# Kernel optimization log

Measured on AMD Instinct MI355X. Metric: run time of the kernel, lower is better.

The kernel has to match this reference:

```python
import jax
import jax.numpy as jnp
from jax import lax
import numpy as np


D_MODEL = 1024
BATCH = 16
SEQ = 4096
DEPTH = 4

CHUNK = 64
N_META = 16
N_HEADS_A = 8
HEAD_DIM = 64
D_A = N_HEADS_A * HEAD_DIM
N_IDX_HEADS = 8
IDX_DIM = HEAD_DIM
TOPK_MAX = 256
POOL_WINDOWS = (2, 4, 8, 16)
N_POOL_GROUPS = len(POOL_WINDOWS)
D_B = D_MODEL // 2
POOL_GROUP_DIM = D_B // N_POOL_GROUPS
Q_BLOCK = 128
ROPE_THETA = 10000.0
EPS = 1e-6
NEG_INF = -1e30
IN_WIDTHS = (D_A, HEAD_DIM, HEAD_DIM, D_A, D_B, D_B, N_IDX_HEADS * IDX_DIM, IDX_DIM, N_IDX_HEADS, 2 * D_MODEL)
D_IN = sum(IN_WIDTHS)


def rms_norm(x, g):
    xf = x.astype(jnp.float32)
    y = xf * lax.rsqrt(jnp.mean(xf * xf, axis=-1, keepdims=True) + EPS)
    return (y * g.astype(jnp.float32)).astype(x.dtype)


def rope_tables(length, dim):
    inv_freq = 1.0 / (ROPE_THETA ** (jnp.arange(0, dim, 2, dtype=jnp.float32) / dim))
    ang = jnp.arange(length, dtype=jnp.float32)[:, None] * inv_freq[None, :]
    ang = jnp.concatenate([ang, ang], axis=-1)
    return jnp.cos(ang), jnp.sin(ang)


def apply_rope(x, cos, sin):
    half = x.shape[-1] // 2
    xf = x.astype(jnp.float32)
    rot = jnp.concatenate([-xf[..., half:], xf[..., :half]], axis=-1)
    return (xf * cos + rot * sin).astype(x.dtype)


def chunk_id(pos):
    return jnp.where(pos < N_META, 0, 1 + (pos - N_META) // CHUNK)


def indexer_sparse_attention(q, k, v, q_idx, k_idx, w_idx, k_top):
    B, T = q.shape[0], q.shape[1]
    n_blk = -(-T // Q_BLOCK)
    t_pad = n_blk * Q_BLOCK

    def to_blocks(a):
        a = jnp.pad(a, [(0, 0), (0, t_pad - T)] + [(0, 0)] * (a.ndim - 2))
        return jnp.moveaxis(a.reshape((B, n_blk, Q_BLOCK) + a.shape[2:]), 1, 0)

    key_chunk = chunk_id(jnp.arange(T))
    query_chunk = chunk_id(jnp.arange(t_pad)).reshape(n_blk, Q_BLOCK)
    k_idx_f = k_idx.astype(jnp.float32)
    idx_scale = (N_IDX_HEADS ** -0.5) * (IDX_DIM ** -0.5)
    attn_scale = HEAD_DIM ** -0.5
    gather = jax.vmap(lambda table, ids: table[ids])

    def one_block(args):
        qb, qib, wib, qcb = args
        s = jnp.einsum('bqhd,bkd->bqhk', qib.astype(jnp.float32), k_idx_f)
        score = jnp.einsum('bqhk,bqh->bqk', jax.nn.relu(s), wib.astype(jnp.float32) * idx_scale)
        visible = key_chunk[None, :] <= qcb[:, None]
        score = jnp.where(visible[None], score, NEG_INF)
        _, sel = lax.top_k(score, k_top)
        valid = key_chunk[sel] <= qcb[None, :, None]
        kg = gather(k, sel)
        vg = gather(v, sel)
        logits = jnp.einsum('bqhd,bqkd->bqhk', qb, kg).astype(jnp.float32) * attn_scale
        logits = jnp.where(valid[:, :, None, :], logits, NEG_INF)
        p = jax.nn.softmax(logits, axis=-1).astype(vg.dtype)
        return jnp.einsum('bqhk,bqkd->bqhd', p, vg)

    out = lax.map(one_block, (to_blocks(q), to_blocks(q_idx), to_blocks(w_idx), query_chunk))
    return jnp.moveaxis(out, 0, 1).reshape(B, t_pad, N_HEADS_A, HEAD_DIM)[:, :T]


def multiscale_pool(u, pool_w, pool_b, pool_s):
    B, T, C = u.shape
    G = POOL_GROUP_DIM
    uf = u.astype(jnp.float32)
    cs = jnp.concatenate([jnp.zeros((B, 1, C), jnp.float32), jnp.cumsum(uf, axis=1)], axis=1)
    t1 = jnp.arange(1, T + 1, dtype=jnp.float32)
    means = []
    for g, w in enumerate(POOL_WINDOWS):
        csg = cs[..., g * G:(g + 1) * G]
        lag = jnp.concatenate([jnp.zeros((B, w, G), jnp.float32), csg[:, :T + 1 - w]], axis=1)
        cnt = jnp.minimum(t1, float(w))
        means.append((csg[:, 1:] - lag[:, 1:]) / cnt[None, :, None])
    pooled = (jnp.concatenate(means, axis=-1) - uf).astype(u.dtype).reshape(B, T, N_POOL_GROUPS, G)
    mixed = jnp.einsum('btgc,gcd->btgd', pooled, pool_w) + pool_b.reshape(N_POOL_GROUPS, G)
    return mixed.reshape(B, T, C) * pool_s


def hybrid_layer(x, norm_g, w_in, qn_g, kn_g, pool_w, pool_b, pool_s, w_a, w_b, w_out, cos, sin, k_top):
    B, T, _ = x.shape
    h = rms_norm(x, norm_g)
    proj = jnp.einsum('btd,de->bte', h, w_in)
    q, k, v, gate_a, u_b, gate_b, q_idx, k_idx, w_idx, merge = jnp.split(
        proj, np.cumsum(IN_WIDTHS)[:-1].tolist(), axis=-1)
    cos_h, sin_h = cos[:, None, :], sin[:, None, :]
    q = apply_rope(rms_norm(q.reshape(B, T, N_HEADS_A, HEAD_DIM), qn_g), cos_h, sin_h)
    k = apply_rope(rms_norm(k, kn_g), cos, sin)
    q_idx = apply_rope(q_idx.reshape(B, T, N_IDX_HEADS, IDX_DIM), cos_h, sin_h)
    k_idx = apply_rope(k_idx, cos, sin)
    attn = indexer_sparse_attention(q, k, v, q_idx, k_idx, w_idx, k_top).reshape(B, T, D_A)
    y_a = jnp.einsum('bte,ed->btd', attn * jax.nn.silu(gate_a), w_a)
    pooled = multiscale_pool(u_b, pool_w, pool_b, pool_s)
    y_b = jnp.einsum('bte,ed->btd', pooled * jax.nn.silu(gate_b), w_b)
    g_a, g_b = jnp.split(jax.nn.sigmoid(merge), 2, axis=-1)
    return x + jnp.einsum('btd,de->bte', g_a * y_a + g_b * y_b, w_out)


def setup_inputs(seed: int = 0) -> dict:
    key = jax.random.key(seed)
    ks = jax.random.split(key, 12)

    def nrm(k, shape, scale):
        return scale * jax.random.normal(k, shape, jnp.float32)

    return {
        'x': nrm(ks[0], (BATCH, SEQ, D_MODEL), 1.0),
        'meta_tokens': nrm(ks[1], (N_META, D_MODEL), 1.0),
        'norm_gain': 1.0 + nrm(ks[2], (DEPTH, D_MODEL), 0.05),
        'w_in': nrm(ks[3], (DEPTH, D_MODEL, D_IN), D_MODEL ** -0.5),
        'q_norm_gain': 1.0 + nrm(ks[4], (DEPTH, HEAD_DIM), 0.05),
        'k_norm_gain': 1.0 + nrm(ks[5], (DEPTH, HEAD_DIM), 0.05),
        'pool_w': nrm(ks[6], (DEPTH, N_POOL_GROUPS, POOL_GROUP_DIM, POOL_GROUP_DIM), POOL_GROUP_DIM ** -0.5),
        'pool_b': nrm(ks[7], (DEPTH, D_B), 0.02),
        'pool_scale': 1.0 + nrm(ks[8], (DEPTH, D_B), 0.1),
        'w_branch_a': nrm(ks[9], (DEPTH, D_A, D_MODEL), D_A ** -0.5),
        'w_branch_b': nrm(ks[10], (DEPTH, D_B, D_MODEL), D_B ** -0.5),
        'w_out': nrm(ks[11], (DEPTH, D_MODEL, D_MODEL), D_MODEL ** -0.5),
    }


def reference(x, meta_tokens, norm_gain, w_in, q_norm_gain, k_norm_gain, pool_w, pool_b, pool_scale,
              w_branch_a, w_branch_b, w_out):
    B, S, _ = x.shape
    k_top = min(TOPK_MAX, S // 4)
    meta = jnp.broadcast_to(meta_tokens.astype(x.dtype)[None], (B, N_META, D_MODEL))
    h = jnp.concatenate([meta, x], axis=1)
    T = S + N_META
    cos, sin = rope_tables(T, HEAD_DIM)
    for l in range(DEPTH):
        h = hybrid_layer(h, norm_gain[l], w_in[l], q_norm_gain[l], k_norm_gain[l], pool_w[l], pool_b[l],
                         pool_scale[l], w_branch_a[l], w_branch_b[l], w_out[l], cos, sin, k_top)
    return h[:, N_META:]
```

## Files before the change

kernel.hip:

```cpp
#include <hip/hip_runtime.h>
#include <hip/hip_cooperative_groups.h>
#include <cstdio>
#include <cstdint>
namespace cg = cooperative_groups;

#ifndef PROBE_DOUBLE
#define PROBE_DOUBLE 0
#endif
#ifndef PER_PHASE_LAUNCH
#define PER_PHASE_LAUNCH 0
#endif

#define LAS __attribute__((address_space(3)))
#define GAS __attribute__((address_space(1)))
typedef _Float16 h16;
typedef _Float16 h16x8 __attribute__((ext_vector_type(8)));
typedef _Float16 h16x4 __attribute__((ext_vector_type(4)));
typedef _Float16 h16x2 __attribute__((ext_vector_type(2)));
typedef __fp16 fp16x4 __attribute__((__vector_size__(4 * sizeof(__fp16))));
typedef float f32x2 __attribute__((ext_vector_type(2)));
typedef float f32x4 __attribute__((ext_vector_type(4)));
typedef float f32x16 __attribute__((ext_vector_type(16)));
typedef unsigned u32x4 __attribute__((ext_vector_type(4)));
typedef unsigned u32x2 __attribute__((ext_vector_type(2)));
// ... 437 lines not shown
        const double rev = (double)ang * 0.15915494309189533577;
        const double fr = rev - __builtin_rint(rev);
        const float rf = (float)fr;
        f32x2 o; o.x = __builtin_amdgcn_cosf(rf); o.y = __builtin_amdgcn_sinf(rf);
        cs[i] = o;
    }
}

__device__ __forceinline__ void norm_phase(const Args& a, int l, int wave_s) {
    const int tid0 = otid(wave_s), bid = obid();
    const int wave = tid0 >> 6, lane = tid0 & 63;
    const int gw = bid * 8 + wave, NGW = gridDim.x * 8;
    const f32x4* gp = (const f32x4*)(a.norm_g + (size_t)l * DM) + lane;
    f32x4 gn[4];
#pragma unroll
    for (int j = 0; j < 4; ++j) gn[j] = gp[64 * j];
    h16* H = (h16*)(a.ws + WS_H);
    for (int row = gw; row < R; row += 2 * NGW) {
        const int row2 = row + NGW < R ? row + NGW : row;
        const f32x4* xr = (const f32x4*)xrow_src(a, l, row) + lane;
        const f32x4* xr2 = (const f32x4*)xrow_src(a, l, row2) + lane;
        f32x4 v[4], w[4]; float s = 0.f, s2 = 0.f;
#pragma unroll
        for (int j = 0; j < 4; ++j) { v[j] = xr[64 * j]; w[j] = xr2[64 * j]; }
#pragma unroll
        for (int j = 0; j < 4; ++j) { s += (v[j].x * v[j].x + v[j].y * v[j].y) + (v[j].z * v[j].z + v[j].w * v[j].w); s2 += (w[j].x * w[j].x + w[j].y * w[j].y) + (w[j].z * w[j].z + w[j].w * w[j].w); }
        const float rs = 1.0f / sqrtf(wave_sum(s) * (1.0f / DM) + EPS), rs2 = 1.0f / sqrtf(wave_sum(s2) * (1.0f / DM) + EPS);
        u32x2* o8 = (u32x2*)(H + (size_t)row * DM) + lane; u32x2* o82 = (u32x2*)(H + (size_t)row2 * DM) + lane;
#pragma unroll
        for (int j = 0; j < 4; ++j) { u32x2 o; o.x = pk2h(v[j].x * rs * gn[j].x, v[j].y * rs * gn[j].y); o.y = pk2h(v[j].z * rs * gn[j].z, v[j].w * rs * gn[j].w); o8[64 * j] = o; }
        if (row2 != row) {
#pragma unroll
            for (int j = 0; j < 4; ++j) { u32x2 o; o.x = pk2h(w[j].x * rs2 * gn[j].x, w[j].y * rs2 * gn[j].y); o.y = pk2h(w[j].z * rs2 * gn[j].z, w[j].w * rs2 * gn[j].w); o82[64 * j] = o; }
        }
    }
}

template <int W>
__device__ __forceinline__ void pool_stage(const h16* up, int t, LAS h16* dst) {
    const int cnt = (t + 1 < W) ? (t + 1) : W;
    float sum[16], u0[16];
#pragma unroll
    for (int jj = 0; jj < W; ++jj) {
        const bool ok = jj < cnt;
        const h16* p = up - (size_t)(ok ? jj : 0) * NP;
        const h16x8 v0 = *(const h16x8*)p, v1 = *(const h16x8*)(p + 8);
        if (jj == 0) {
#pragma unroll
            for (int e = 0; e < 8; ++e) { u0[e] = (float)v0[e]; u0[8 + e] = (float)v1[e]; sum[e] = u0[e]; sum[8 + e] = u0[8 + e]; }
        } else {
#pragma unroll
            for (int e = 0; e < 8; ++e) { sum[e] += ok ? (float)v0[e] : 0.f; sum[8 + e] += ok ? (float)v1[e] : 0.f; }
        }
    }
    const float ic = 1.0f / (float)cnt;
    u32x4 o0, o1;
    o0.x = pk2h(sum[0] * ic - u0[0], sum[1] * ic - u0[1]); o0.y = pk2h(sum[2] * ic - u0[2], sum[3] * ic - u0[3]);
    o0.z = pk2h(sum[4] * ic - u0[4], sum[5] * ic - u0[5]); o0.w = pk2h(sum[6] * ic - u0[6], sum[7] * ic - u0[7]);
    o1.x = pk2h(sum[8] * ic - u0[8], sum[9] * ic - u0[9]); o1.y = pk2h(sum[10] * ic - u0[10], sum[11] * ic - u0[11]);
    o1.z = pk2h(sum[12] * ic - u0[12], sum[13] * ic - u0[13]); o1.w = pk2h(sum[14] * ic - u0[14], sum[15] * ic - u0[15]);
    *(LAS u32x4*)dst = o0; *(LAS u32x4*)(dst + 8) = o1;
}
template <int W>
__device__ __forceinline__ void pool_loop(const Args& a, int l, LAS unsigned char* lds, int tid, int w, int Gg, int wave, int lane) {
    constexpr int g = W == 2 ? 0 : W == 4 ? 1 : W == 8 ? 2 : 3;
    const h16* PROJ = (const h16*)(a.ws + WS_PROJ);
    h16* BB = (h16*)(a.ws + WS_BB);
    LAS h16* PT0 = (LAS h16*)lds;
    const int fr = lane & 15, fq = lane >> 4, tok = tid >> 3, cseg = tid & 7;
    const int NIT = (R / 64) * 4, step = 4 * Gg;
    const h16* wp = (const h16*)(a.ws + WS_WP) + (size_t)l * 4 * 128 * 128 + ((size_t)g * 128 + 16 * wave + fr) * 128 + 8 * fq;
    h16x8 wf[4];
#pragma unroll
    for (int kk = 0; kk < 4; ++kk) wf[kk] = *(const h16x8*)(wp + 32 * kk);
    const int col = g * 128 + 16 * wave + 4 * fq;
    const f32x4 pb = *(const f32x4*)(a.pool_b + l * 512 + col), ps = *(const f32x4*)(a.pool_s + l * 512 + col);
    constexpr int WP = W < 8 ? W : 8;
    h16x8 v[2 * WP];
#define POOL_LOAD(item_) do { const int _row = ((item_) >> 2) * 64 + tok, _t = _row % T; const int _cnt = (_t + 1 < W) ? (_t + 1) : W; \
        const h16* _up = PROJ + (size_t)_row * NP + C_UB + g * 128 + cseg * 16; \
        _Pragma("unroll") for (int jj = 0; jj < WP; ++jj) { const h16* _p = _up - (size_t)(jj < _cnt ? jj : 0) * NP; v[2 * jj] = *(const h16x8*)_p; v[2 * jj + 1] = *(const h16x8*)(_p + 8); } } while (0)
#define POOL_SUM(item_, buf_) do { const int _row = ((item_) >> 2) * 64 + tok, _t = _row % T; const int _cnt = (_t + 1 < W) ? (_t + 1) : W; \
        float sum[16], u0[16]; \
        _Pragma("unroll") for (int e = 0; e < 8; ++e) { u0[e] = (float)v[0][e]; u0[8 + e] = (float)v[1][e]; sum[e] = u0[e]; sum[8 + e] = u0[8 + e]; } \
        _Pragma("unroll") for (int jj = 1; jj < WP; ++jj) { const bool ok = jj < _cnt; _Pragma("unroll") for (int e = 0; e < 8; ++e) { sum[e] += ok ? (float)v[2 * jj][e] : 0.f; sum[8 + e] += ok ? (float)v[2 * jj + 1][e] : 0.f; } } \
        if (W > WP) { const h16* _up = PROJ + (size_t)_row * NP + C_UB + g * 128 + cseg * 16; \
            _Pragma("unroll") for (int jj = WP; jj < W; ++jj) { const bool ok = jj < _cnt; const h16* _p = _up - (size_t)(ok ? jj : 0) * NP; const h16x8 w0 = *(const h16x8*)_p, w1 = *(const h16x8*)(_p + 8); \
                _Pragma("unroll") for (int e = 0; e < 8; ++e) { sum[e] += ok ? (float)w0[e] : 0.f; sum[8 + e] += ok ? (float)w1[e] : 0.f; } } } \
        const float ic = 1.0f / (float)_cnt; u32x4 o0, o1; \
        o0.x = pk2h(sum[0] * ic - u0[0], sum[1] * ic - u0[1]); o0.y = pk2h(sum[2] * ic - u0[2], sum[3] * ic - u0[3]); \
        o0.z = pk2h(sum[4] * ic - u0[4], sum[5] * ic - u0[5]); o0.w = pk2h(sum[6] * ic - u0[6], sum[7] * ic - u0[7]); \
        o1.x = pk2h(sum[8] * ic - u0[8], sum[9] * ic - u0[9]); o1.y = pk2h(sum[10] * ic - u0[10], sum[11] * ic - u0[11]); \
        o1.z = pk2h(sum[12] * ic - u0[12], sum[13] * ic - u0[13]); o1.w = pk2h(sum[14] * ic - u0[14], sum[15] * ic - u0[15]); \
        LAS h16* _dst = PT0 + (buf_) * (64 * 136) + tok * 136 + cseg * 16; *(LAS u32x4*)_dst = o0; *(LAS u32x4*)(_dst + 8) = o1; } while (0)
    int item = 4 * w + g, buf = 0;
    if (item < NIT) { POOL_LOAD(item); POOL_SUM(item, 0); }
    __syncthreads();
    for (; item < NIT; item += step, buf ^= 1) {
        const int nitem = item + step; const bool has_next = nitem < NIT;
        const int row0 = (item >> 2) * 64;
        if (has_next) POOL_LOAD(nitem);
        h16x4 gb[4];
#pragma unroll
        for (int mt = 0; mt < 4; ++mt) gb[mt] = *(const h16x4*)(PROJ + (size_t)(row0 + 16 * mt + fr) * NP + C_GB + col);
        const LAS h16* PT = PT0 + buf * (64 * 136);
#pragma unroll
        for (int mt = 0; mt < 4; ++mt) {
            f32x4 acc = {0.f, 0.f, 0.f, 0.f};
#pragma unroll
            for (int kk = 0; kk < 4; ++kk) { const h16x8 af = *(const LAS h16x8*)(PT + (16 * mt + fr) * 136 + 32 * kk + 8 * fq);
                acc = __builtin_amdgcn_mfma_f32_16x16x32_f16(wf[kk], af, acc, 0, 0, 0); }
            const size_t row = (size_t)(row0 + 16 * mt + fr);
            u32x2 o; o.x = pk2h((acc[0] + pb[0]) * ps[0] * (float)gb[mt][0], (acc[1] + pb[1]) * ps[1] * (float)gb[mt][1]);
            o.y = pk2h((acc[2] + pb[2]) * ps[2] * (float)gb[mt][2], (acc[3] + pb[3]) * ps[3] * (float)gb[mt][3]);
            *(u32x2*)(BB + row * 512 + col) = o;
        }
        if (has_next) POOL_SUM(nitem, buf ^ 1);
        __syncthreads();
    }
#undef POOL_LOAD
#undef POOL_SUM
}
__device__ __forceinline__ void prep_phase(const Args& a, int l, LAS unsigned char* lds, int wave_s) {
    const int tid = otid(wave_s), bid = obid(), wave = tid >> 6, lane = tid & 63;
    h16* PROJ = (h16*)(a.ws + WS_PROJ);
    const f32x2* cs = (const f32x2*)(a.ws + WS_ROPE);
    {
        h16* KC = (h16*)(a.ws + WS_KC); h16* VC = (h16*)(a.ws + WS_VC); h16* KIC = (h16*)(a.ws + WS_KIC);
        const int gw = bid * 8 + wave, NGW = gridDim.x * 8;
        const int j = lane & 31, isidx = lane >> 5;
        const float g1 = a.kn_g[l * 64 + j], g2 = a.kn_g[l * 64 + 32 + j];
        for (int row0 = gw; row0 < R; row0 += 4 * NGW) {
            float x1[4], x2[4]; f32x2 c[4]; h16* base[4]; bool ok[4]; int rowi[4]; h16 vv[4];
#pragma unroll
            for (int r = 0; r < 4; ++r) { const int rr = row0 + r * NGW; ok[r] = rr < R; const int row = ok[r] ? rr : row0; rowi[r] = row;
                base[r] = PROJ + (size_t)row * NP + (isidx ? C_KI : C_K);
                x1[r] = (float)base[r][j]; x2[r] = (float)base[r][j + 32]; c[r] = cs[(row % T) * 32 + j]; vv[r] = PROJ[(size_t)row * NP + C_V + lane]; }
#pragma unroll
            for (int r = 0; r < 4; ++r) {
                float ss = x1[r] * x1[r] + x2[r] * x2[r];
#pragma unroll
                for (int o = 1; o < 32; o <<= 1) ss += __shfl_xor(ss, o);
                float y1 = x1[r], y2 = x2[r];
                if (!isidx) { const float rs = 1.0f / sqrtf(ss * (1.0f / 64.0f) + EPS); y1 *= rs * g1; y2 *= rs * g2; }
                if (ok[r]) { const h16 o1 = (h16)(y1 * c[r].x - y2 * c[r].y), o2 = (h16)(y2 * c[r].x + y1 * c[r].y);
                    if (isidx) { const int bb = rowi[r] / T, tt = rowi[r] - bb * T;
                        KIC[((size_t)(bb * 8 + (j >> 3)) * T + tt) * 8 + (j & 7)] = o1; KIC[((size_t)(bb * 8 + 4 + (j >> 3)) * T + tt) * 8 + (j & 7)] = o2; }
                    else { h16* dst = KC + (size_t)rowi[r] * 64; dst[j] = o1; dst[j + 32] = o2; }
                    VC[(size_t)rowi[r] * 64 + lane] = vv[r]; }
            }
        }
    }
    {
        const int G = (int)gridDim.x, t0 = (G * 40) >> 8, t1 = (G * 90) >> 8, t2 = (G * 156) >> 8;
        if (t0 >= 1 && t1 > t0 && t2 > t1 && G > t2) {
            if (bid < t0) pool_loop<2>(a, l, lds, tid, bid, t0, wave, lane); else if (bid < t1) pool_loop<4>(a, l, lds, tid, bid - t0, t1 - t0, wave, lane);
            else if (bid < t2) pool_loop<8>(a, l, lds, tid, bid - t1, t2 - t1, wave, lane); else pool_loop<16>(a, l, lds, tid, bid - t2, G - t2, wave, lane);
        }
    }
}

__device__ __forceinline__ float wave_min(float v) {
#pragma unroll
    for (int o = 1; o < 64; o <<= 1) v = fminf(v, __shfl_xor(v, o));
    return v;
}
__device__ __forceinline__ float wave_max(float v) {
#pragma unroll
    for (int o = 1; o < 64; o <<= 1) v = fmaxf(v, __shfl_xor(v, o));
    return v;
}
__device__ __forceinline__ int mbcnt(unsigned long long m) { return (int)__builtin_amdgcn_mbcnt_hi((unsigned)(m >> 32), __builtin_amdgcn_mbcnt_lo((unsigned)m, 0u)); }

__device__ __forceinline__ void select_topk(const LAS float* sc, int n, LAS unsigned* hist, LAS unsigned short* sel, int lane, float lo, float hi) {
    LAS unsigned short* cand = (LAS unsigned short*)hist;
    const LAS f32x4* sc4 = (const LAS f32x4*)sc;
    const int n4 = n >> 2;
    int need = 256, nsel = 0;
    const int nit = (n + 63) >> 6, nit4 = (n4 + 63) >> 6;
    for (int iter = 0; iter < 64; ++iter) {
        if (!(lo < hi)) {
            for (int it = 0; it < nit; ++it) { const int idx = it * 64 + lane; const bool act = idx < n && sc[idx < n ? idx : 0] == lo;
                const unsigned long long mk = __ballot(act); const int pos = nsel + mbcnt(mk);
                if (act && pos < 256) sel[pos] = (unsigned short)idx;
                nsel += __popcll(mk); }
            break;
        }
#pragma unroll
        for (int j = 0; j < 8; ++j) hist[lane * 8 + j] = 0u;
        LDS_FENCE();
        const float scale = 512.0f / (hi - lo), nls = -lo * scale;
        if (iter == 0) {
#pragma unroll 2
            for (int q = lane; q < n4; q += 64) { const f32x4 v4 = sc4[q];
#pragma unroll
                for (int e = 0; e < 4; ++e) { int bin = (int)__builtin_fmaf(v4[e], scale, nls); bin = bin > 511 ? 511 : bin;
                    __hip_atomic_fetch_add(hist + bin, 1u, __ATOMIC_RELAXED, __HIP_MEMORY_SCOPE_WORKGROUP); } }
        } else {
#pragma unroll 2
            for (int q = lane; q < n4; q += 64) { const f32x4 v4 = sc4[q];
#pragma unroll
                for (int e = 0; e < 4; ++e) { const float v = v4[e];
                    if (v >= lo && v <= hi) { int bin = (int)__builtin_fmaf(v, scale, nls); bin = bin > 511 ? 511 : bin;
                        __hip_atomic_fetch_add(hist + bin, 1u, __ATOMIC_RELAXED, __HIP_MEMORY_SCOPE_WORKGROUP); } } }
        }
        LDS_FENCE();
        unsigned wd[8]; int tot = 0;
#pragma unroll
        for (int j = 0; j < 8; ++j) { wd[j] = hist[lane * 8 + j]; tot += (int)wd[j]; }
        int suf = tot;
#pragma unroll
        for (int o = 1; o < 64; o <<= 1) { const int tq = __shfl_down(suf, o); suf += (lane + o < 64) ? tq : 0; }
        const int above = suf - tot;
        const bool has = (above < need) && (suf >= need);
        int bstar = 0, cgt = 0;
        {
            int run = above; bool found = false;
#pragma unroll
            for (int bb = 7; bb >= 0; --bb) { const int c = (int)wd[bb];
                if (!found && run + c >= need) { found = true; bstar = lane * 8 + bb; cgt = run; }
                run += c; }
        }
        const unsigned long long hm = __ballot(has);
        const int src = (int)__builtin_ctzll(hm ? hm : 1ull);
        bstar = __shfl(bstar, src); cgt = __shfl(cgt, src);
        LDS_FENCE();
        float lo2 = 3.0e38f, hi2 = -3.0e38f; int ncand = 0;
        if (iter == 0) {
            const float thr_gt = bstar >= 511 ? 3.0e38f : (float)(bstar + 1), thr_eq = bstar == 0 ? -3.0e38f : (float)bstar;
            int cl = 0;
#pragma unroll 2
            for (int q = lane; q < n4; q += 64) { const f32x4 v4 = sc4[q];
#pragma unroll
                for (int e = 0; e < 4; ++e) cl += (__builtin_fmaf(v4[e], scale, nls) >= thr_gt) ? 1 : 0; }
            int incl = cl;
#pragma unroll
            for (int o = 1; o < 64; o <<= 1) { const int tq = __shfl_up(incl, o); incl += (lane >= o) ? tq : 0; }
            int wpos = nsel + incl - cl;
            for (int it = 0; it < nit4; ++it) { const int q = it * 64 + lane; const bool inr = q < n4; const f32x4 v4 = sc4[inr ? q : 0];
                bool eqv[4]; bool anyeq = false;
#pragma unroll
                for (int e = 0; e < 4; ++e) { const float t = __builtin_fmaf(v4[e], scale, nls); const bool gt = inr && t >= thr_gt; eqv[e] = inr && !gt && t >= thr_eq; anyeq = anyeq || eqv[e];
                    if (gt) { sel[wpos] = (unsigned short)(4 * q + e); ++wpos; } }
                if (__ballot(anyeq)) {
#pragma unroll
                    for (int e = 0; e < 4; ++e) { const unsigned long long me = __ballot(eqv[e]);
                        if (eqv[e]) { const int p = ncand + mbcnt(me); if (p < 1024) cand[p] = (unsigned short)(4 * q + e); lo2 = fminf(lo2, v4[e]); hi2 = fmaxf(hi2, v4[e]); }
                        ncand += __popcll(me); } } }
            nsel += cgt;
        } else {
        for (int it = 0; it < nit4; ++it) { const int q = it * 64 + lane; const bool inr = q < n4; const f32x4 v4 = sc4[inr ? q : 0];
            bool eqv[4]; bool anyeq = false;
#pragma unroll
            for (int e = 0; e < 4; ++e) { const float v = v4[e]; const int idx = 4 * q + e;
                const bool act = inr && v >= lo && v <= hi;
                int bin = (int)__builtin_fmaf(v, scale, nls); bin = bin > 511 ? 511 : bin;
                const bool gt = act && bin > bstar; eqv[e] = act && bin == bstar; anyeq = anyeq || eqv[e];
                const unsigned long long mg = __ballot(gt);
                if (gt) sel[nsel + mbcnt(mg)] = (unsigned short)idx;
                nsel += __popcll(mg); }
            if (__ballot(anyeq)) {
#pragma unroll
                for (int e = 0; e < 4; ++e) { const unsigned long long me = __ballot(eqv[e]);
                    if (eqv[e]) { const int p = ncand + mbcnt(me); if (p < 1024) cand[p] = (unsigned short)(4 * q + e); lo2 = fminf(lo2, v4[e]); hi2 = fmaxf(hi2, v4[e]); }
                    ncand += __popcll(me); } } }
        }
        need -= cgt;
        LDS_FENCE();
        if (ncand == need) { for (int i = lane; i < ncand; i += 64) sel[nsel + i] = cand[i]; break; }
        if (ncand <= 256) {
            const int rounds = (ncand + 63) >> 6;
            for (int rd = 0; rd < rounds; ++rd) { const int i = rd * 64 + lane; const bool ok = i < ncand;
                const int idx = cand[ok ? i : 0]; const float v = sc[idx]; int rank = 0;
                for (int j = 0; j < ncand; ++j) { const int ij = cand[j]; const float vj = sc[ij]; rank += (vj > v || (vj == v && ij < idx)) ? 1 : 0; }
                if (ok && rank < need) sel[nsel + rank] = (unsigned short)idx; }
            break;
        }
        lo = wave_min(lo2); hi = wave_max(hi2);
    }
    LDS_FENCE();
}

__device__ __forceinline__ void attn_phase(const Args& a, int l, LAS unsigned char* lds, int wave_s) {
    const int tid = otid(wave_s), bid = obid(), wave = __builtin_amdgcn_readfirstlane(tid >> 6), lane0 = tid & 63;
    LAS float* SC = (LAS float*)(lds + L_SC);
    LAS unsigned char* HQ = lds + L_HQ;
    LAS unsigned short* sel = (LAS unsigned short*)(lds + L_SEL) + wave * 256;
    LAS h16* QA = (LAS h16*)(lds + L_QA) + wave * 512;
    const h16* PROJ = (const h16*)(a.ws + WS_PROJ);
    const h16* KC = (const h16*)(a.ws + WS_KC); const h16* VC = (const h16*)(a.ws + WS_VC); const h16* KIC = (const h16*)(a.ws + WS_KIC);
    h16* AA = (h16*)(a.ws + WS_AA);
    const f32x2* cs = (const f32x2*)(a.ws + WS_ROPE);
    const int xg = bid & 7; constexpr int NJ = 2 * (T / 8);
    unsigned* cntp = (unsigned*)(a.ws + WS_BAR) + 4096 + (l * 8 + xg) * 64;
    volatile LAS unsigned* TK = (volatile LAS unsigned*)(lds + L_BARST + 16);
    if (wave == 0 && lane0 == 0) TK[0] = __hip_atomic_fetch_add(cntp, 1u, __ATOMIC_RELAXED, __HIP_MEMORY_SCOPE_AGENT);
    __syncthreads();
    int cur = __builtin_amdgcn_readfirstlane((int)TK[0]);
    h16x8 n_xqi, n_xq; h16 n_wi = (h16)0.f; f32x4 n_rc[4]; h16x8 n_B[4];
    {
        const int lane = lane0;
        const int j = cur < NJ ? cur : 0; const int b = xg + 8 * (j & 1), g = (T / 8 - 1) - (j >> 1), t = 8 * g + wave; const size_t row = (size_t)(b * T + t);
        n_xqi = *(const h16x8*)(PROJ + row * NP + C_QI + lane * 8); n_xq = *(const h16x8*)(PROJ + row * NP + C_Q + lane * 8);
        if (lane < 8) n_wi = PROJ[row * NP + C_WI + lane];
#pragma unroll
        for (int e = 0; e < 4; ++e) n_rc[e] = *(const f32x4*)(cs + t * 32 + (lane & 3) * 8 + 2 * e);
        { const h16* kp = KIC + ((size_t)(b * 8 + (lane >> 5)) * T + wave * 32 + (lane & 31)) * 8;
#pragma unroll
          for (int kk = 0; kk < 4; ++kk) n_B[kk] = *(const h16x8*)(kp + (size_t)kk * 2 * T * 8); }
    }
    for (int it = 0; cur < NJ; ++it) {
        if (wave == 0 && lane0 == 0) TK[(it + 1) & 1] = __hip_atomic_fetch_add(cntp, 1u, __ATOMIC_RELAXED, __HIP_MEMORY_SCOPE_AGENT);
        const int b = xg + 8 * (cur & 1), g = (T / 8 - 1) - (cur >> 1);
        const int t0 = 8 * g, n = (t0 < NMETA) ? NMETA : NMETA + 64 * (1 + ((t0 - NMETA) >> 6));
        const int rowbase = b * T, t = t0 + wave;
        const size_t myrow = (size_t)(rowbase + t);
        const int cnt = n < 256 ? n : 256;
        const char* KCb = (const char*)(KC + (size_t)rowbase * 64); const char* VCb = (const char*)(VC + (size_t)rowbase * 64);
        {
            int lane1 = lane0; asm volatile("" : "+v"(lane1)); const int lane = lane1;
            const int piece = lane & 7;
            LAS h16* QS = (LAS h16*)HQ; LAS float* WSs = (LAS float*)(HQ + 8192);
            float c[8], sn[8];
#pragma unroll
            for (int e = 0; e < 4; ++e) { c[2 * e] = n_rc[e][0]; sn[2 * e] = n_rc[e][1]; c[2 * e + 1] = n_rc[e][2]; sn[2 * e + 1] = n_rc[e][3]; }
            if (n > 256) {
                float y[8];
#pragma unroll
                for (int e = 0; e < 8; ++e) { const float xe = (float)n_xqi[e], xp = __shfl_xor(xe, 4); y[e] = piece < 4 ? xe * c[e] - xp * sn[e] : xe * c[e] + xp * sn[e]; }
                u32x4 o; o.x = pk2h(y[0], y[1]); o.y = pk2h(y[2], y[3]); o.z = pk2h(y[4], y[5]); o.w = pk2h(y[6], y[7]);
                *(LAS u32x4*)(QS + wave * 512 + lane * 8) = o;
                if (lane < 8) WSs[wave * 8 + lane] = (float)n_wi * 0.04419417382415922f;
            }
            {
                const f32x4 g0 = *(const f32x4*)(a.qn_g + l * 64 + piece * 8), g1 = *(const f32x4*)(a.qn_g + l * 64 + piece * 8 + 4);
                float xf[8], ss = 0.f;
#pragma unroll
                for (int e = 0; e < 8; ++e) { xf[e] = (float)n_xq[e]; ss += xf[e] * xf[e]; }
                ss += __shfl_xor(ss, 1); ss += __shfl_xor(ss, 2); ss += __shfl_xor(ss, 4);
                const float rs = 1.0f / sqrtf(ss * (1.0f / 64.0f) + EPS);
                float y[8];
#pragma unroll
                for (int e = 0; e < 8; ++e) { const float ye = xf[e] * rs * (e < 4 ? g0[e & 3] : g1[e & 3]), yp = __shfl_xor(ye, 4); y[e] = piece < 4 ? ye * c[e] - yp * sn[e] : ye * c[e] + yp * sn[e]; }
                u32x4 o; o.x = pk2h(y[0], y[1]); o.y = pk2h(y[2], y[3]); o.z = pk2h(y[4], y[5]); o.w = pk2h(y[6], y[7]);
                *(LAS u32x4*)(QA + lane * 8) = o;
            }
        }
        if (n > 256) {
            LAS h16* QS = (LAS h16*)HQ; LAS float* WSs = (LAS float*)(HQ + 8192);
            __syncthreads();
            {
                int lane2 = lane0; asm volatile("" : "+v"(lane2)); const int lane = lane2;
                const int i = lane & 31, gg = i >> 3, hr = (i >> 2) & 1, jj = i & 3, hg = lane >> 5;
                const int qrow = (gg >> 1) * 2 + hr, head = (gg & 1) * 4 + jj;
                h16x8 Af[2][4];
#pragma unroll
                for (int rt = 0; rt < 2; ++rt)
#pragma unroll
                    for (int kk = 0; kk < 4; ++kk) Af[rt][kk] = *(const LAS h16x8*)(QS + (rt * 4 + qrow) * 512 + head * 64 + kk * 16 + hg * 8);
                f32x4 wv[2][2][2];
#pragma unroll
                for (int rt = 0; rt < 2; ++rt)
#pragma unroll
                    for (int hf = 0; hf < 2; ++hf) { const int q = rt * 4 + hf * 2 + hg; wv[rt][hf][0] = *(const LAS f32x4*)(WSs + q * 8); wv[rt][hf][1] = *(const LAS f32x4*)(WSs + q * 8 + 4); }
                const int ntile = (n + 31) >> 5;
                float mn0 = 3.0e38f, mn1 = 3.0e38f, mn2 = 3.0e38f, mn3 = 3.0e38f, mx0 = -3.0e38f, mx1 = -3.0e38f, mx2 = -3.0e38f, mx3 = -3.0e38f;
                h16x8 Bn[4];
#pragma unroll
                for (int kk = 0; kk < 4; ++kk) Bn[kk] = n_B[kk];
                for (int tile = wave; tile < ntile; tile += 8) {
                    const int key = tile * 32 + i;
                    h16x8 Bf[4];
#pragma unroll
                    for (int kk = 0; kk < 4; ++kk) Bf[kk] = Bn[kk];
                    { const int keyn = key + 256, keyc = keyn < n ? keyn : n - 1;
                      const h16* kp = KIC + ((size_t)(b * 8 + hg) * T + keyc) * 8;
#pragma unroll
                      for (int kk = 0; kk < 4; ++kk) Bn[kk] = *(const h16x8*)(kp + (size_t)kk * 2 * T * 8); }
                    f32x16 acc0, acc1;
#pragma unroll
                    for (int e = 0; e < 16; ++e) { acc0[e] = 0.f; acc1[e] = 0.f; }
#pragma unroll
                    for (int kk = 0; kk < 4; ++kk) { acc0 = __builtin_amdgcn_mfma_f32_32x32x16_f16(Af[0][kk], Bf[kk], acc0, 0, 0, 0); acc1 = __builtin_amdgcn_mfma_f32_32x32x16_f16(Af[1][kk], Bf[kk], acc1, 0, 0, 0); }
                    float s00 = 0.f, s01 = 0.f, s10 = 0.f, s11 = 0.f;
#pragma unroll
                    for (int r = 0; r < 8; ++r) { const float w0 = wv[0][0][r >> 2][r & 3], w1 = wv[0][1][r >> 2][r & 3], w2 = wv[1][0][r >> 2][r & 3], w3 = wv[1][1][r >> 2][r & 3];
                        s00 += w0 * fmaxf(acc0[r], 0.f); s01 += w1 * fmaxf(acc0[8 + r], 0.f); s10 += w2 * fmaxf(acc1[r], 0.f); s11 += w3 * fmaxf(acc1[8 + r], 0.f); }
                    SC[(0 + hg) * SCW + key] = s00; SC[(2 + hg) * SCW + key] = s01; SC[(4 + hg) * SCW + key] = s10; SC[(6 + hg) * SCW + key] = s11;
                    mn0 = fminf(mn0, s00); mx0 = fmaxf(mx0, s00); mn1 = fminf(mn1, s01); mx1 = fmaxf(mx1, s01);
                    mn2 = fminf(mn2, s10); mx2 = fmaxf(mx2, s10); mn3 = fminf(mn3, s11); mx3 = fmaxf(mx3, s11);
                }
#pragma unroll
                for (int o = 1; o < 32; o <<= 1) { mn0 = fminf(mn0, __shfl_xor(mn0, o)); mx0 = fmaxf(mx0, __shfl_xor(mx0, o)); mn1 = fminf(mn1, __shfl_xor(mn1, o)); mx1 = fmaxf(mx1, __shfl_xor(mx1, o));
                    mn2 = fminf(mn2, __shfl_xor(mn2, o)); mx2 = fmaxf(mx2, __shfl_xor(mx2, o)); mn3 = fminf(mn3, __shfl_xor(mn3, o)); mx3 = fmaxf(mx3, __shfl_xor(mx3, o)); }
                if (i == 0) { LAS f32x2* MM = (LAS f32x2*)(lds + L_MM) + wave * 8;
                    MM[0 + hg] = (f32x2){mn0, mx0}; MM[2 + hg] = (f32x2){mn1, mx1}; MM[4 + hg] = (f32x2){mn2, mx2}; MM[6 + hg] = (f32x2){mn3, mx3}; }
            }
            __syncthreads();
            {
                float lo = 3.0e38f, hi = -3.0e38f;
                const LAS f32x2* MM = (const LAS f32x2*)(lds + L_MM);
#pragma unroll
                for (int w8 = 0; w8 < 8; ++w8) { const f32x2 m = MM[w8 * 8 + wave]; lo = fminf(lo, m[0]); hi = fmaxf(hi, m[1]); }
                int lane4 = lane0; asm volatile("" : "+v"(lane4));
                select_topk(SC + wave * SCW, n, (LAS unsigned*)(HQ + wave * 2048), sel, lane4, lo, hi);
            }
        } else {
            for (int i = lane0; i < n; i += 64) sel[i] = (unsigned short)i;
            LDS_FENCE();
            __syncthreads();
        }
        const int nxt = __builtin_amdgcn_readfirstlane((int)TK[(it + 1) & 1]);
        int lane5 = lane0; asm volatile("" : "+v"(lane5));
        {
        const int lane = lane5, fr = lane & 15, fq = lane >> 4, piece = lane & 7;
        h16x8 Qf[2];
        Qf[0] = *(const LAS h16x8*)(QA + (fr & 7) * 64 + fq * 8); Qf[1] = *(const LAS h16x8*)(QA + (fr & 7) * 64 + 32 + fq * 8);
        f32x4 s[16];
        u32x4 vr[16];
#define ATT_KEYS(keys, c) do { const int _p0 = (lane >> 3) * 32 + 16 * (c); \
            if (cnt < 256) { _Pragma("unroll") for (int i = 0; i < 16; ++i) { const int _p = _p0 + i; keys[i] = sel[_p < cnt ? _p : cnt - 1]; } } \
            else { const u32x4 _w0 = *(const LAS u32x4*)(sel + _p0), _w1 = *(const LAS u32x4*)(sel + _p0 + 8); \
                _Pragma("unroll") for (int i = 0; i < 4; ++i) { keys[2 * i] = (int)(_w0[i] & 0xffffu); keys[2 * i + 1] = (int)(_w0[i] >> 16); keys[8 + 2 * i] = (int)(_w1[i] & 0xffffu); keys[8 + 2 * i + 1] = (int)(_w1[i] >> 16); } } } while (0)
        LAS unsigned char* VS = (LAS unsigned char*)(SC + wave * SCW);
        {
            u32x4 kr[2][16];
#pragma unroll
            for (int c = 0; c < 2; ++c) {
                int keys[16];
#pragma unroll
                ATT_KEYS(keys, c);
                __builtin_amdgcn_sched_barrier(0);
#pragma unroll
                for (int i = 0; i < 16; ++i) kr[c][i] = *(const u32x4*)(KCb + (unsigned)(keys[i] * 128 + piece * 16));
                __builtin_amdgcn_sched_barrier(0);
            }
#pragma unroll
            for (int c = 0; c < 2; ++c) {
#pragma unroll
                for (int i = 0; i < 16; ++i) { const int sl = 8 * i + (lane >> 3); *(LAS u32x4*)(VS + sl * 128 + ((piece ^ ((sl >> 1) & 7)) * 16)) = kr[c][i]; }
                LDS_FENCE();
#pragma unroll
                for (int tl = 0; tl < 8; ++tl) {
                    const int sl = 16 * tl + fr, sw = (sl >> 1) & 7;
                    const h16x8 a0 = *(const LAS h16x8*)(VS + sl * 128 + ((fq ^ sw) * 16)), a1 = *(const LAS h16x8*)(VS + sl * 128 + (((4 + fq) ^ sw) * 16));
                    f32x4 z = {0.f, 0.f, 0.f, 0.f};
                    z = __builtin_amdgcn_mfma_f32_16x16x32_f16(a0, Qf[0], z, 0, 0, 0);
                    s[8 * c + tl] = __builtin_amdgcn_mfma_f32_16x16x32_f16(a1, Qf[1], z, 0, 0, 0);
                }
                LDS_ORDER();
            }
            __builtin_amdgcn_sched_barrier(0);
            int keysv[16];
#pragma unroll
            ATT_KEYS(keysv, 0);
            __builtin_amdgcn_sched_barrier(0);
#pragma unroll
            for (int i = 0; i < 16; ++i) vr[i] = *(const u32x4*)(VCb + (unsigned)(keysv[i] * 128 + piece * 16));
            __builtin_amdgcn_sched_barrier(0);
        }
        float mx = -3.0e38f;
        if (cnt < 256) {
#pragma unroll
            for (int tau = 0; tau < 16; ++tau)
#pragma unroll
                for (int j = 0; j < 4; ++j) { const int x = 4 * fq + j, pos = (x & 7) * 32 + (tau >> 3) * 16 + 2 * (tau & 7) + (x >> 3); if (pos >= cnt) s[tau][j] = -1.0e30f; }
        }
#pragma unroll
        for (int tau = 0; tau < 16; ++tau)
#pragma unroll
            for (int j = 0; j < 4; ++j) mx = fmaxf(mx, s[tau][j]);
        mx = fmaxf(mx, __shfl_xor(mx, 16)); mx = fmaxf(mx, __shfl_xor(mx, 32));
        float sum = 0.f;
        const float cscale = 0.125f * 1.44269504088896340736f;
        const float mxc = mx * cscale;
#pragma unroll
        for (int tau = 0; tau < 16; ++tau)
#pragma unroll
            for (int j = 0; j < 4; ++j) { const float p = __builtin_amdgcn_exp2f(__builtin_fmaf(s[tau][j], cscale, -mxc)); s[tau][j] = p; sum += p; }
        sum += __shfl_xor(sum, 16); sum += __shfl_xor(sum, 32);
        const float inv = 1.0f / sum;
        h16x8 Pf[8];
#pragma unroll
        for (int kk = 0; kk < 8; ++kk)
#pragma unroll
            for (int e = 0; e < 4; ++e) { Pf[kk][e] = (h16)s[2 * kk][e]; Pf[kk][4 + e] = (h16)s[2 * kk + 1][e]; }
        f32x4 o[4];
#pragma unroll
        for (int d = 0; d < 4; ++d) o[d] = (f32x4){0.f, 0.f, 0.f, 0.f};
        const int lg = lane & 15;
        h16x8 gav;
#pragma unroll
        for (int c = 0; c < 2; ++c) {
#pragma unroll
            for (int i = 0; i < 16; ++i) { const int sl = 8 * i + (lane >> 3);
                *(LAS u32x4*)(VS + sl * 128 + (((piece >> 1) ^ ((sl >> 1) & 3)) * 32) + (piece & 1) * 16) = vr[i]; }
            if (c == 0) {
                int keys[16];
#pragma unroll
                ATT_KEYS(keys, 1);
                __builtin_amdgcn_sched_barrier(0);
#pragma unroll
                for (int i = 0; i < 16; ++i) vr[i] = *(const u32x4*)(VCb + (unsigned)(keys[i] * 128 + piece * 16));
                gav = *(const h16x8*)(PROJ + myrow * NP + C_GA + lane * 8);
                __builtin_amdgcn_sched_barrier(0);
            } else {
                {
                    const int nj = nxt < NJ ? nxt : cur;
                    const int nb = xg + 8 * (nj & 1), ng = (T / 8 - 1) - (nj >> 1), nt = 8 * ng + wave; const size_t nrow = (size_t)(nb * T + nt);
                    n_xqi = *(const h16x8*)(PROJ + nrow * NP + C_QI + lane * 8); n_xq = *(const h16x8*)(PROJ + nrow * NP + C_Q + lane * 8);
                    if (lane < 8) n_wi = PROJ[nrow * NP + C_WI + lane];
#pragma unroll
                    for (int e = 0; e < 4; ++e) n_rc[e] = *(const f32x4*)(cs + nt * 32 + (lane & 3) * 8 + 2 * e);
                    { const h16* kp = KIC + ((size_t)(nb * 8 + (lane >> 5)) * T + wave * 32 + (lane & 31)) * 8;
#pragma unroll
                      for (int kk = 0; kk < 4; ++kk) n_B[kk] = *(const h16x8*)(kp + (size_t)kk * 2 * T * 8); }
                }
                __builtin_amdgcn_sched_barrier(0);
            }
            LDS_FENCE();
            {
                h16x8 vfa[4], vfb[4];
#define PV_READ(dst, kk_) do { const int rowA = 32 * (kk_) + 4 * fq + (lg >> 2), rowB = rowA + 16; _Pragma("unroll") for (int d = 0; d < 4; ++d) { \
                    const fp16x4 vlo = __builtin_amdgcn_ds_read_tr16_b64_v4f16((LAS fp16x4*)(VS + rowA * 128 + ((d ^ ((rowA >> 1) & 3)) * 32) + (lg & 3) * 8)); \
                    const fp16x4 vhi = __builtin_amdgcn_ds_read_tr16_b64_v4f16((LAS fp16x4*)(VS + rowB * 128 + ((d ^ ((rowB >> 1) & 3)) * 32) + (lg & 3) * 8)); \
                    const h16x4 wl = __builtin_bit_cast(h16x4, vlo), wh = __builtin_bit_cast(h16x4, vhi); \
                    dst[d][0] = wl[0]; dst[d][1] = wl[1]; dst[d][2] = wl[2]; dst[d][3] = wl[3]; dst[d][4] = wh[0]; dst[d][5] = wh[1]; dst[d][6] = wh[2]; dst[d][7] = wh[3]; } } while (0)
#define PV_MMA(src, kk_) do { _Pragma("unroll") for (int d = 0; d < 4; ++d) o[d] = __builtin_amdgcn_mfma_f32_16x16x32_f16(Pf[4 * c + (kk_)], src[d], o[d], 0, 0, 0); } while (0)
                PV_READ(vfa, 0); __builtin_amdgcn_sched_barrier(0);
                PV_READ(vfb, 1); __builtin_amdgcn_sched_barrier(0);
                PV_MMA(vfa, 0);  __builtin_amdgcn_sched_barrier(0);
                PV_READ(vfa, 2); __builtin_amdgcn_sched_barrier(0);
                PV_MMA(vfb, 1);  __builtin_amdgcn_sched_barrier(0);
                PV_READ(vfb, 3); __builtin_amdgcn_sched_barrier(0);
                PV_MMA(vfa, 2);  __builtin_amdgcn_sched_barrier(0);
                PV_MMA(vfb, 3);  __builtin_amdgcn_sched_barrier(0);
#undef PV_READ
#undef PV_MMA
            }
            LDS_ORDER();
        }
        LAS h16* OT = (LAS h16*)VS; LAS float* IV = (LAS float*)(VS + 1024);
        if (fq < 2) {
#pragma unroll
            for (int d = 0; d < 4; ++d)
#pragma unroll
                for (int j = 0; j < 4; ++j) OT[(4 * fq + j) * 64 + 16 * d + fr] = (h16)(o[d][j] * 0.00390625f);
        }
        if (lane < 8) IV[lane] = inv * 256.0f;
        LDS_FENCE();
        {
            const float hinv = IV[lane >> 3];
            const h16x8 ov = *(const LAS h16x8*)(OT + lane * 8);
            float r[8];
#pragma unroll
            for (int e = 0; e < 8; ++e) r[e] = (float)ov[e] * hinv * (float)gav[e];
            u32x4 ow; ow.x = pk2h(r[0], r[1]); ow.y = pk2h(r[2], r[3]); ow.z = pk2h(r[4], r[5]); ow.w = pk2h(r[6], r[7]);
            *(u32x4*)(AA + myrow * 512 + lane * 8) = ow;
        }
        }
        __syncthreads();
        cur = nxt;
    }
}

#define XB_TMO      128
#define XB_XCNT(j)  (256  + 64 * (j))
#define XB_XSUB(j)  (1280 + 64 * (j))
#define XB_XGEN(j)  (2304 + 64 * (j))
#define XB_TOP      3328
#define XB_TOPGEN   3392
#define XCD_BAR_WORDS 3456
#define XB_SPIN_CAP (1u << 20)
__device__ __forceinline__ unsigned xb_ld(unsigned* p)              { return __hip_atomic_load(p, __ATOMIC_RELAXED, __HIP_MEMORY_SCOPE_AGENT); }
__device__ __forceinline__ unsigned xb_add(unsigned* p, unsigned v) { return __hip_atomic_fetch_add(p, v, __ATOMIC_RELAXED, __HIP_MEMORY_SCOPE_AGENT); }
__device__ __forceinline__ unsigned xb_xcc_id() { return (unsigned)__builtin_amdgcn_s_getreg((3 << 11) | 20) & 0xFu; }
#define XB_SPIN(cond, bar) do { unsigned _sp = 0; while (cond) { __builtin_amdgcn_s_sleep(1); \
    if ((++_sp & 255u) == 0u) { if (xb_ld(&(bar)[XB_TMO])) break; if (_sp > XB_SPIN_CAP) { atomicAdd(&(bar)[XB_TMO], 1u); break; } } } } while (0)
struct XcdBarrier { unsigned* bar; unsigned x; volatile LAS unsigned* st; };
__device__ __forceinline__ XcdBarrier xcd_barrier_post(unsigned* bar, volatile LAS unsigned* st) {
    XcdBarrier b; b.bar = bar; b.x = xb_xcc_id(); b.st = st;
    if (threadIdx.x == 0) (void)xb_add(&bar[XB_XCNT(b.x)], 1u);
    return b;
}
__device__ __forceinline__ void xcd_barrier_complete(unsigned* bar, unsigned x, unsigned& nloc, unsigned& nx) {
    const unsigned G = gridDim.x * gridDim.y * gridDim.z;
    unsigned sum, cnt, mine, sp = 0u;
    for (;;) {
        sum = 0u; cnt = 0u; mine = 0u;
#pragma unroll
        for (unsigned j = 0; j < 16; ++j) { const unsigned c = xb_ld(&bar[XB_XCNT(j)]); sum += c; cnt += (c > 0u) ? 1u : 0u; mine = (j == x) ? c : mine; }
        if (sum == G) break;
        __builtin_amdgcn_s_sleep(1);
        if ((++sp & 255u) == 0u) { if (xb_ld(&bar[XB_TMO])) break; if (sp > XB_SPIN_CAP) { atomicAdd(&bar[XB_TMO], 1u); break; } }
    }
    nloc = mine > 0u ? mine : 1u; nx = cnt > 0u ? cnt : 1u;
}
__device__ __forceinline__ void xcd_barrier(const XcdBarrier& b, int wave_s) {
    asm volatile("s_waitcnt vmcnt(0)" ::: "memory");
    __syncthreads();
    if (wave_s == 0 && olane() == 0) {
        unsigned* bar = b.bar;
        __builtin_amdgcn_s_waitcnt(0);
        unsigned nloc = b.st[0], nx = b.st[1];
        if (nloc == 0u) { xcd_barrier_complete(bar, b.x, nloc, nx); b.st[0] = nloc; b.st[1] = nx; }
        const unsigned old = xb_add(&bar[XB_XSUB(b.x)], 1u);
        const unsigned gen = old / nloc;
        if (old + 1u == (gen + 1u) * nloc) {
            __builtin_amdgcn_fence(__ATOMIC_RELEASE, "agent");
            asm volatile("s_waitcnt vmcnt(0)" ::: "memory");
            const unsigned og = xb_add(&bar[XB_TOP], 1u);
            const unsigned tg = og / nx;
            if (og + 1u == (tg + 1u) * nx) xb_add(&bar[XB_TOPGEN], 1u);
            else XB_SPIN(xb_ld(&bar[XB_TOPGEN]) == tg, bar);
            __builtin_amdgcn_fence(__ATOMIC_ACQUIRE, "agent");
            xb_add(&bar[XB_XGEN(b.x)], 1u);
            asm volatile("s_waitcnt vmcnt(0)" ::: "memory");
        } else {
            XB_SPIN(xb_ld(&bar[XB_XGEN(b.x)]) == gen, bar);
            __builtin_amdgcn_fence(__ATOMIC_ACQUIRE, "agent");
            asm volatile("s_waitcnt vmcnt(0)" ::: "memory");
        }
    }
    __syncthreads();
}

__device__ __forceinline__ void run_phase(int ph, LAS unsigned char* lds, int wave_s) {
    const Args a = opaque_args();
#ifndef SKIP_P0
    if (ph == 0) { p0_phase(a, lds, wave_s); norm_phase(a, 0, wave_s); return; }
#endif
    const int l = (ph - 1) / 6, k = (ph - 1) % 6;
    pg8::StaticOrder S;
    if (k == 0) {
        pg8::Gemm g{(const h16*)(a.ws + WS_H), (const h16*)(a.ws + WS_WIN) + (size_t)l * NP * DM, R, NP, DM, nullptr, nullptr};
        S.init(R, NP, (int)gridDim.x, obid());
        EpiProj E{(h16*)(a.ws + WS_PROJ)};
#ifndef SKIP_G1
        pg8::gemm_phase(lds, g, S, E, wave_s);
#if PROBE_DOUBLE == 1
        pg8::gemm_phase(lds, g, S, E, wave_s);
#endif
#endif
    } else if (k == 1) {
#ifndef SKIP_PREP
        prep_phase(a, l, lds, wave_s);
#endif
    } else if (k == 2) {
#ifndef SKIP_ATTN
        attn_phase(a, l, lds, wave_s);
#if PROBE_DOUBLE == 2
        attn_phase(a, l, lds, wave_s);
#endif
#endif
    } else if (k == 3) {
        S.init(RM, DM, (int)gridDim.x, obid());
        { pg8::Gemm g{(const h16*)(a.ws + WS_AA), (const h16*)(a.ws + WS_WA) + (size_t)l * DM * 512, RM, DM, 512, (const h16*)(a.ws + WS_BB), (const h16*)(a.ws + WS_WB) + (size_t)l * DM * 512};
          EpiMerge2 E{(h16*)(a.ws + WS_H), (const h16*)(a.ws + WS_PROJ) + C_MG};
#ifndef SKIP_G2
          gemm_tail<1>(a, l, wave_s);
          pg8::gemm_phase<EpiMerge2, pg8::StaticOrder, true>(lds, g, S, E, wave_s);
#endif
        }
    } else if (k == 4) {
        S.init(RM, DM, (int)gridDim.x, obid());
        pg8::Gemm g{(const h16*)(a.ws + WS_H), (const h16*)(a.ws + WS_WO) + (size_t)l * DM * DM, RM, DM, DM, nullptr, nullptr};
        EpiResid E{l == 0 ? a.x : a.out, l == 0 ? a.meta : (const float*)(a.ws + WS_META), l == 0 ? 0 : NMETA * DM, a.out, (float*)(a.ws + WS_META)};
#ifndef SKIP_G3
        gemm_tail<2>(a, l, wave_s);
// ... 55 lines not shown
```

Measured before the change: 8.567 ms.

## Use DPP wave scans in top-k, retune pool split, drop prefetched index keys

Replaces the shuffle-based prefix and suffix scans in the histogram top-k selection with DPP row-shift/broadcast scans plus readlane, and uses readlane instead of shfl to broadcast the selected bin. Removes the cross-iteration prefetch of the first indexer-key tile (n_B), loading it directly at use time with a clamped key index. Also shifts the block split thresholds among the pooling-window groups. The DPP scans cut LDS-routed shuffle traffic in a hot serial loop, while dropping the prefetch frees registers but exposes the first tile's load latency.

```diff
diff --git a/kernel.hip b/kernel.hip
--- a/kernel.hip
+++ b/kernel.hip
@@ -613,7 +613,7 @@
         }
     }
     {
-        const int G = (int)gridDim.x, t0 = (G * 40) >> 8, t1 = (G * 90) >> 8, t2 = (G * 156) >> 8;
+        const int G = (int)gridDim.x, t0 = (G * 47) >> 8, t1 = (G * 101) >> 8, t2 = (G * 166) >> 8;
         if (t0 >= 1 && t1 > t0 && t2 > t1 && G > t2) {
             if (bid < t0) pool_loop<2>(a, l, lds, tid, bid, t0, wave, lane); else if (bid < t1) pool_loop<4>(a, l, lds, tid, bid - t0, t1 - t0, wave, lane);
             else if (bid < t2) pool_loop<8>(a, l, lds, tid, bid - t1, t2 - t1, wave, lane); else pool_loop<16>(a, l, lds, tid, bid - t2, G - t2, wave, lane);
@@ -633,6 +633,15 @@
 }
 __device__ __forceinline__ int mbcnt(unsigned long long m) { return (int)__builtin_amdgcn_mbcnt_hi((unsigned)(m >> 32), __builtin_amdgcn_mbcnt_lo((unsigned)m, 0u)); }
 
+__device__ __forceinline__ int wave_incl_scan(int v) {
+    v += __builtin_amdgcn_update_dpp(0, v, 0x111, 0xf, 0xf, false);
+    v += __builtin_amdgcn_update_dpp(0, v, 0x112, 0xf, 0xf, false);
+    v += __builtin_amdgcn_update_dpp(0, v, 0x114, 0xf, 0xf, false);
+    v += __builtin_amdgcn_update_dpp(0, v, 0x118, 0xf, 0xf, false);
+    v += __builtin_amdgcn_update_dpp(0, v, 0x142, 0xa, 0xf, false);
+    v += __builtin_amdgcn_update_dpp(0, v, 0x143, 0xc, 0xf, false);
+    return v;
+}
 __device__ __forceinline__ void select_topk(const LAS float* sc, int n, LAS unsigned* hist, LAS unsigned short* sel, int lane, float lo, float hi) {
     LAS unsigned short* cand = (LAS unsigned short*)hist;
     const LAS f32x4* sc4 = (const LAS f32x4*)sc;
@@ -669,10 +678,8 @@
         unsigned wd[8]; int tot = 0;
 #pragma unroll
         for (int j = 0; j < 8; ++j) { wd[j] = hist[lane * 8 + j]; tot += (int)wd[j]; }
-        int suf = tot;
-#pragma unroll
-        for (int o = 1; o < 64; o <<= 1) { const int tq = __shfl_down(suf, o); suf += (lane + o < 64) ? tq : 0; }
-        const int above = suf - tot;
+        const int incl_t = wave_incl_scan(tot);
+        const int above = __builtin_amdgcn_readlane(incl_t, 63) - incl_t, suf = above + tot;
         const bool has = (above < need) && (suf >= need);
         int bstar = 0, cgt = 0;
         {
@@ -684,7 +691,7 @@
         }
         const unsigned long long hm = __ballot(has);
         const int src = (int)__builtin_ctzll(hm ? hm : 1ull);
-        bstar = __shfl(bstar, src); cgt = __shfl(cgt, src);
+        { const int srcu = __builtin_amdgcn_readfirstlane(src); bstar = __builtin_amdgcn_readlane(bstar, srcu); cgt = __builtin_amdgcn_readlane(cgt, srcu); }
         LDS_FENCE();
         float lo2 = 3.0e38f, hi2 = -3.0e38f; int ncand = 0;
         if (iter == 0) {
@@ -694,9 +701,7 @@
             for (int q = lane; q < n4; q += 64) { const f32x4 v4 = sc4[q];
 #pragma unroll
                 for (int e = 0; e < 4; ++e) cl += (__builtin_fmaf(v4[e], scale, nls) >= thr_gt) ? 1 : 0; }
-            int incl = cl;
-#pragma unroll
-            for (int o = 1; o < 64; o <<= 1) { const int tq = __shfl_up(incl, o); incl += (lane >= o) ? tq : 0; }
+            const int incl = wave_incl_scan(cl);
             int wpos = nsel + incl - cl;
             for (int it = 0; it < nit4; ++it) { const int q = it * 64 + lane; const bool inr = q < n4; const f32x4 v4 = sc4[inr ? q : 0];
                 bool eqv[4]; bool anyeq = false;
@@ -758,7 +763,7 @@
     if (wave == 0 && lane0 == 0) TK[0] = __hip_atomic_fetch_add(cntp, 1u, __ATOMIC_RELAXED, __HIP_MEMORY_SCOPE_AGENT);
     __syncthreads();
     int cur = __builtin_amdgcn_readfirstlane((int)TK[0]);
-    h16x8 n_xqi, n_xq; h16 n_wi = (h16)0.f; f32x4 n_rc[4]; h16x8 n_B[4];
+    h16x8 n_xqi, n_xq; h16 n_wi = (h16)0.f; f32x4 n_rc[4];
     {
         const int lane = lane0;
         const int j = cur < NJ ? cur : 0; const int b = xg + 8 * (j & 1), g = (T / 8 - 1) - (j >> 1), t = 8 * g + wave; const size_t row = (size_t)(b * T + t);
@@ -766,9 +771,6 @@
         if (lane < 8) n_wi = PROJ[row * NP + C_WI + lane];
 #pragma unroll
         for (int e = 0; e < 4; ++e) n_rc[e] = *(const f32x4*)(cs + t * 32 + (lane & 3) * 8 + 2 * e);
-        { const h16* kp = KIC + ((size_t)(b * 8 + (lane >> 5)) * T + wave * 32 + (lane & 31)) * 8;
-#pragma unroll
-          for (int kk = 0; kk < 4; ++kk) n_B[kk] = *(const h16x8*)(kp + (size_t)kk * 2 * T * 8); }
     }
     for (int it = 0; cur < NJ; ++it) {
         if (wave == 0 && lane0 == 0) TK[(it + 1) & 1] = __hip_atomic_fetch_add(cntp, 1u, __ATOMIC_RELAXED, __HIP_MEMORY_SCOPE_AGENT);
@@ -827,8 +829,10 @@
                 const int ntile = (n + 31) >> 5;
                 float mn0 = 3.0e38f, mn1 = 3.0e38f, mn2 = 3.0e38f, mn3 = 3.0e38f, mx0 = -3.0e38f, mx1 = -3.0e38f, mx2 = -3.0e38f, mx3 = -3.0e38f;
                 h16x8 Bn[4];
-#pragma unroll
-                for (int kk = 0; kk < 4; ++kk) Bn[kk] = n_B[kk];
+                { const int key = wave * 32 + i, keyc = key < n ? key : n - 1;
+                  const h16* kp = KIC + ((size_t)(b * 8 + hg) * T + keyc) * 8;
+#pragma unroll
+                  for (int kk = 0; kk < 4; ++kk) Bn[kk] = *(const h16x8*)(kp + (size_t)kk * 2 * T * 8); }
                 for (int tile = wave; tile < ntile; tile += 8) {
                     const int key = tile * 32 + i;
                     h16x8 Bf[4];
@@ -973,9 +977,6 @@
                     if (lane < 8) n_wi = PROJ[nrow * NP + C_WI + lane];
 #pragma unroll
                     for (int e = 0; e < 4; ++e) n_rc[e] = *(const f32x4*)(cs + nt * 32 + (lane & 3) * 8 + 2 * e);
-                    { const h16* kp = KIC + ((size_t)(nb * 8 + (lane >> 5)) * T + wave * 32 + (lane & 31)) * 8;
-#pragma unroll
-                      for (int kk = 0; kk < 4; ++kk) n_B[kk] = *(const h16x8*)(kp + (size_t)kk * 2 * T * 8); }
                 }
                 __builtin_amdgcn_sched_barrier(0);
             }
```

Measured after the change: 8.526 ms. No clear change (-0.5%).
